# Performance work log

Hardware: AMD Instinct MI355X
Metric: run time of the kernel (lower is better)

## Reference

```python
import math
import jax, jax.numpy as jnp
from jax import lax

D_MODEL = 1024
BATCH = 16
SEQ = 2048
DEPTH = 2

GRID_W = 64
CTX_LEN = 256
ROPE_THETA = 10000.0
NORM_EPS = 1e-6
SUBLN_EPS = 1e-5
LN_EPS = 1e-5
Q_BLOCK = 128

A_GROUPS = 8
A_WIDTH = D_MODEL // 2
A_GROUP_DIM = A_WIDTH // A_GROUPS
A_CHUNK = 128

B_HEADS = 4
B_HEAD_DIM = 64
B_V_DIM = 2 * B_HEAD_DIM
B_WIDTH = B_HEADS * B_V_DIM
B_QK = B_HEADS * 2 * B_HEAD_DIM

EVEN_IN = 3 * A_WIDTH + 2 * B_QK + 2 * B_WIDTH
EVEN_MIX = A_WIDTH + B_WIDTH
EVEN_SPLITS = (A_WIDTH, 2 * A_WIDTH, 3 * A_WIDTH, 3 * A_WIDTH + B_QK,
               3 * A_WIDTH + 2 * B_QK, 3 * A_WIDTH + 2 * B_QK + B_WIDTH)

C_HEADS = 8
C_NOPE = 128
C_ROPE = 64
C_V = 128
C_Q_RANK = 256
C_KV_RANK = 128
C_WIDTH = C_HEADS * C_V
ODD_IN = C_Q_RANK + C_KV_RANK + C_ROPE + C_WIDTH
ODD_SPLITS = (C_Q_RANK, C_Q_RANK + C_KV_RANK, C_Q_RANK + C_KV_RANK + C_ROPE)

N_EVEN = (DEPTH + 1) // 2
N_ODD = DEPTH // 2


F32 = jnp.float32


def rms_norm(x, w, eps=NORM_EPS):
    xf = x.astype(F32)
    y = xf * lax.rsqrt(jnp.mean(xf * xf, axis=-1, keepdims=True) + eps)
    return (y * w.astype(F32)).astype(x.dtype)


def layer_norm(x, w, b, eps=LN_EPS):
    xf = x.astype(F32)
    mu = jnp.mean(xf, axis=-1, keepdims=True)
    xc = xf - mu
    y = xc * lax.rsqrt(jnp.mean(xc * xc, axis=-1, keepdims=True) + eps)
    return (y * w.astype(F32) + b.astype(F32)).astype(x.dtype)


def adaln_terms(cond, w_ada, b_ada):
    m = jax.nn.silu(cond) @ w_ada + b_ada
    return jnp.split(m, 3, axis=-1)


def axial_rope_tables(seq, dim):
    rows = seq // GRID_W
    row = jnp.repeat(jnp.arange(rows), GRID_W).astype(F32)
    col = jnp.tile(jnp.arange(GRID_W), rows).astype(F32)
    half = dim // 2
    inv = ROPE_THETA ** (-jnp.arange(0, half, 2, dtype=F32) / half)
    ang_r = row[:, None] * inv[None, :]
    ang_c = col[:, None] * inv[None, :]
    ang = jnp.concatenate([ang_r, ang_r, ang_c, ang_c], axis=-1)
    return jnp.cos(ang), jnp.sin(ang)


def apply_rope(x, cos, sin):
    extra = x.ndim - 3
    shp = (1, cos.shape[0]) + (1,) * extra + (cos.shape[1],)
    c = cos.reshape(shp)
    s = sin.reshape(shp)
    seg = x.reshape(x.shape[:-1] + (2, 2, x.shape[-1] // 4))
    rot = jnp.concatenate([-seg[..., 1:, :], seg[..., :1, :]], axis=-2).reshape(x.shape)
    return (x.astype(F32) * c + rot.astype(F32) * s).astype(x.dtype)


def sweep_query_blocks(fn, q):
    b, s = q.shape[0], q.shape[1]
    nb = s // Q_BLOCK
    qb = jnp.moveaxis(q.reshape((b, nb, Q_BLOCK) + q.shape[2:]), 1, 0)
    ob = lax.map(fn, qb)
    return jnp.moveaxis(ob, 0, 1).reshape((b, s) + ob.shape[3:])


def spatial_gating(u, v, w_s, b_s, ln_w, ln_b):
    bsz, length, _ = v.shape
    vn = layer_norm(v, ln_w, ln_b)
    vc = vn.reshape(bsz, length // A_CHUNK, A_CHUNK, A_GROUPS, A_GROUP_DIM)
    mixed = jnp.einsum('gpq,bnqgd->bnpgd', w_s, vc) + b_s.T[None, None, :, :, None]
    return u * mixed.reshape(bsz, length, A_WIDTH)


def diff_attn_core(q, k, v, lam):
    s = jnp.einsum('bqhmd,bkhmd->bhmqk', q, k).astype(F32) * (B_HEAD_DIM ** -0.5)
    p = jax.nn.softmax(s, axis=-1)
    a = p[:, :, 0] - lam * p[:, :, 1]
    return jnp.einsum('bhqk,bkhd->bqhd', a.astype(v.dtype), v)


def mla_core(q, k, v):
    s = jnp.einsum('bqhd,bkhd->bhqk', q, k).astype(F32) * ((C_NOPE + C_ROPE) ** -0.5)
    p = jax.nn.softmax(s, axis=-1)
    return jnp.einsum('bhqk,bkhd->bqhd', p.astype(v.dtype), v)


def even_mixer(xl, xc, need_ctx, li, w_in, w_s, b_s, ln_w, ln_b, lq1, lk1, lq2, lk2, subln_w, w_out):
    bsz, seq, _ = xl.shape
    clen = xc.shape[1]
    cos, sin = axial_rope_tables(seq, B_HEAD_DIM)
    lam_init = 0.8 - 0.6 * math.exp(-0.3 * li)
    lam = (jnp.exp(jnp.sum(lq1.astype(F32) * lk1.astype(F32)))
           - jnp.exp(jnp.sum(lq2.astype(F32) * lk2.astype(F32))) + lam_init)

    au_l, av_l, az_l, bq_l, bk_l, bv_l, bz_l = jnp.split(xl @ w_in, EVEN_SPLITS, axis=-1)
    au_c, av_c, az_c, bq_c, bk_c, bv_c, bz_c = jnp.split(xc @ w_in, EVEN_SPLITS, axis=-1)

    def a_branch(u, v, z):
        return spatial_gating(jax.nn.gelu(u, approximate=False), jax.nn.gelu(v, approximate=False),
                              w_s, b_s, ln_w, ln_b) * jax.nn.silu(z)

    def b_post(o, z, length):
        o = rms_norm(o, subln_w, SUBLN_EPS) * (1.0 - lam_init)
        return o.reshape(bsz, length, B_WIDTH) * jax.nn.silu(z)

    qk_shape_l = (bsz, seq, B_HEADS, 2, B_HEAD_DIM)
    qk_shape_c = (bsz, clen, B_HEADS, 2, B_HEAD_DIM)
    q_l = apply_rope(bq_l.reshape(qk_shape_l), cos, sin)
    k_l = apply_rope(bk_l.reshape(qk_shape_l), cos, sin)
    v_l = bv_l.reshape(bsz, seq, B_HEADS, B_V_DIM)
    k_c = bk_c.reshape(qk_shape_c)
    v_c = bv_c.reshape(bsz, clen, B_HEADS, B_V_DIM)
    k_all = jnp.concatenate([k_c, k_l], axis=1)
    v_all = jnp.concatenate([v_c, v_l], axis=1)

    ob_l = sweep_query_blocks(lambda qb: diff_attn_core(qb, k_all, v_all, lam), q_l)
    out_l = jnp.concatenate([a_branch(au_l, av_l, az_l), b_post(ob_l, bz_l, seq)], axis=-1) @ w_out

    out_c = None
    if need_ctx:
        q_c = bq_c.reshape(qk_shape_c)
        ob_c = diff_attn_core(q_c, k_c, v_c, lam)
        out_c = jnp.concatenate([a_branch(au_c, av_c, az_c), b_post(ob_c, bz_c, clen)], axis=-1) @ w_out
    return out_l, out_c


def odd_mixer(xl, xc, need_ctx, w_in, q_norm_w, wq_b, kv_norm_w, wkv_b, w_out):
    bsz, seq, _ = xl.shape
    clen = xc.shape[1]
    cos, sin = axial_rope_tables(seq, C_ROPE)

    cq_l, ckv_l, kr_l, z_l = jnp.split(xl @ w_in, ODD_SPLITS, axis=-1)
    cq_c, ckv_c, kr_c, z_c = jnp.split(xc @ w_in, ODD_SPLITS, axis=-1)

    def queries(cq, length):
        q = (rms_norm(cq, q_norm_w) @ wq_b).reshape(bsz, length, C_HEADS, C_NOPE + C_ROPE)
        return q[..., :C_NOPE], q[..., C_NOPE:]

    def keys_values(ckv, k_rope, length):
        kv = (rms_norm(ckv, kv_norm_w) @ wkv_b).reshape(bsz, length, C_HEADS, C_NOPE + C_V)
        k_rope_h = jnp.broadcast_to(k_rope[:, :, None, :], (bsz, length, C_HEADS, C_ROPE))
        return jnp.concatenate([kv[..., :C_NOPE], k_rope_h], axis=-1), kv[..., C_NOPE:]

    qn_l, qr_l = queries(cq_l, seq)
    q_l = jnp.concatenate([qn_l, apply_rope(qr_l, cos, sin)], axis=-1)
    kr_l_rot = apply_rope(kr_l[:, :, None, :], cos, sin)[:, :, 0, :]
    k_l, v_l = keys_values(ckv_l, kr_l_rot, seq)
    k_c, v_c = keys_values(ckv_c, kr_c, clen)
    k_all = jnp.concatenate([k_c, k_l], axis=1)
    v_all = jnp.concatenate([v_c, v_l], axis=1)

    o_l = sweep_query_blocks(lambda qb: mla_core(qb, k_all, v_all), q_l)
    out_l = (o_l.reshape(bsz, seq, C_WIDTH) * jax.nn.silu(z_l)) @ w_out

    out_c = None
    if need_ctx:
        qn_c, qr_c = queries(cq_c, clen)
        q_c = jnp.concatenate([qn_c, qr_c], axis=-1)
        o_c = mla_core(q_c, k_c, v_c)
        out_c = (o_c.reshape(bsz, clen, C_WIDTH) * jax.nn.silu(z_c)) @ w_out
    return out_l, out_c


def setup_inputs(seed: int = 0) -> dict:
    key = jax.random.key(seed)
    ks = jax.random.split(key, 32)
    nrm = jax.random.normal
    D = D_MODEL
    return {
        'x': nrm(ks[0], (BATCH, SEQ, D), F32),
        'c': nrm(ks[1], (BATCH, D), F32),
        'ctx': nrm(ks[2], (BATCH, CTX_LEN, D), F32),
        'c_ctx': nrm(ks[3], (D,), F32),
        'norm_w': 1.0 + 0.02 * nrm(ks[4], (DEPTH, D), F32),
        'ada_w': 0.5 * D ** -0.5 * nrm(ks[5], (DEPTH, D, 3 * D), F32),
        'ada_b': 0.01 * nrm(ks[6], (DEPTH, 3 * D), F32),
        'even_w_in': D ** -0.5 * nrm(ks[7], (N_EVEN, D, EVEN_IN), F32),
        'a_ws': A_CHUNK ** -0.5 * nrm(ks[8], (N_EVEN, A_GROUPS, A_CHUNK, A_CHUNK), F32),
        'a_bs': 1.0 + 0.02 * nrm(ks[9], (N_EVEN, A_GROUPS, A_CHUNK), F32),
        'a_ln_w': 1.0 + 0.02 * nrm(ks[10], (N_EVEN, A_WIDTH), F32),
        'a_ln_b': 0.01 * nrm(ks[11], (N_EVEN, A_WIDTH), F32),
        'b_lq1': 0.1 * nrm(ks[12], (N_EVEN, B_HEAD_DIM), F32),
        'b_lk1': 0.1 * nrm(ks[13], (N_EVEN, B_HEAD_DIM), F32),
        'b_lq2': 0.1 * nrm(ks[14], (N_EVEN, B_HEAD_DIM), F32),
        'b_lk2': 0.1 * nrm(ks[15], (N_EVEN, B_HEAD_DIM), F32),
        'b_subln_w': 1.0 + 0.02 * nrm(ks[16], (N_EVEN, B_V_DIM), F32),
        'even_w_out': EVEN_MIX ** -0.5 * nrm(ks[17], (N_EVEN, EVEN_MIX, D), F32),
        'odd_w_in': D ** -0.5 * nrm(ks[18], (N_ODD, D, ODD_IN), F32),
        'c_q_norm_w': 1.0 + 0.02 * nrm(ks[19], (N_ODD, C_Q_RANK), F32),
        'c_wq_b': C_Q_RANK ** -0.5 * nrm(ks[20], (N_ODD, C_Q_RANK, C_HEADS * (C_NOPE + C_ROPE)), F32),
        'c_kv_norm_w': 1.0 + 0.02 * nrm(ks[21], (N_ODD, C_KV_RANK), F32),
        'c_wkv_b': C_KV_RANK ** -0.5 * nrm(ks[22], (N_ODD, C_KV_RANK, C_HEADS * (C_NOPE + C_V)), F32),
        'odd_w_out': C_WIDTH ** -0.5 * nrm(ks[23], (N_ODD, C_WIDTH, D), F32),
        'final_w': 1.0 + 0.02 * nrm(ks[24], (D,), F32),
    }


def reference(x, c, ctx, c_ctx, norm_w, ada_w, ada_b, even_w_in, a_ws, a_bs, a_ln_w, a_ln_b,
              b_lq1, b_lk1, b_lq2, b_lk2, b_subln_w, even_w_out, odd_w_in, c_q_norm_w, c_wq_b,
              c_kv_norm_w, c_wkv_b, odd_w_out, final_w):
    h_lat, h_ctx = x, ctx
    for li in range(DEPTH):
        need_ctx = li < DEPTH - 1
        shift_l, scale_l, gate_l = adaln_terms(c, ada_w[li], ada_b[li])
        shift_c, scale_c, gate_c = adaln_terms(c_ctx, ada_w[li], ada_b[li])
        xl = rms_norm(h_lat, norm_w[li]) * (1.0 + scale_l[:, None, :]) + shift_l[:, None, :]
        xc = rms_norm(h_ctx, norm_w[li]) * (1.0 + scale_c) + shift_c
        if li % 2 == 0:
            e = li // 2
            out_l, out_c = even_mixer(xl, xc, need_ctx, li, even_w_in[e], a_ws[e], a_bs[e],
                                      a_ln_w[e], a_ln_b[e], b_lq1[e], b_lk1[e], b_lq2[e], b_lk2[e],
                                      b_subln_w[e], even_w_out[e])
        else:
            o = li // 2
            out_l, out_c = odd_mixer(xl, xc, need_ctx, odd_w_in[o], c_q_norm_w[o], c_wq_b[o],
                                     c_kv_norm_w[o], c_wkv_b[o], odd_w_out[o])
        h_lat = h_lat + gate_l[:, None, :] * out_l
        if need_ctx:
            h_ctx = h_ctx + gate_c * out_c
    return rms_norm(h_lat, final_w)
```

## Files before the change

### kernel.hip

```cpp
#include <hip/hip_runtime.h>
#include <hip/hip_cooperative_groups.h>
#include <cstdio>
namespace cg = cooperative_groups;

#ifndef ATT_SD0
#define ATT_SD0 2
#endif
#ifndef ONE_LAUNCH
#define ONE_LAUNCH 1
#endif

typedef unsigned short bf16_t;
typedef short bf16x8 __attribute__((ext_vector_type(8)));
typedef short s16x4 __attribute__((ext_vector_type(4)));
typedef float f32x16 __attribute__((ext_vector_type(16)));
typedef float f32x4 __attribute__((ext_vector_type(4)));
typedef unsigned u32x4 __attribute__((ext_vector_type(4)));
typedef unsigned u32x2 __attribute__((ext_vector_type(2)));
#define DEVI __device__ __forceinline__
#define SBAR() __builtin_amdgcn_sched_barrier(0)
DEVI int tidx(int wv) { int l; asm volatile("v_mbcnt_lo_u32_b32 %0, -1, 0\n\tv_mbcnt_hi_u32_b32 %0, -1, %0" : "=v"(l)); return (wv << 6) | l; }

constexpr int NLAT = 32768, NCTX = 4096, NTOK = 36864, KVL = 2304;
constexpr int LDS_BYTES = 147456, LDS_SS = 139264;
// ... 721 lines not shown
  PBAR();
  if (g == 1) PBAR();
  for (int j = 0; j < NT; j += 2) {
    SBAR(); if (j + 2 < NT) KDMA((j + 2) * 64, 0); VDMA(j * 64, 0); SBAR();
    qkt<KW, NQ, QL>(pB0, pB1, K_lds + SHM_K, qr, kcol0, r32, hi, ql);
    if (j > 0) pv_d0(o, vb0 + SHM_V, pa0, pa1, pa2, pa3);
    if (g == 1) VMW();
    PBAR(); SBAR();
    partialSM<SCID>(pA0, pA1, m_reg, mn, al); RESC(al); finishSM(pA0, pA1, al, l_reg, pa0, pa1, pa2, pa3);
    if (g == 0) VMW();
    PBAR(); SBAR();
    if (j + 3 < NT) KDMA((j + 3) * 64, 1);
    VDMA((j + 1) * 64, 1); SBAR();
    if (j + 2 < NT) qkt<KW, NQ, QL>(pA0, pA1, K_lds, qr, kcol0, r32, hi, ql);
    pv_d0(o, vb0, pa0, pa1, pa2, pa3);
    if (g == 1) VMW();
    PBAR(); SBAR();
    partialSM<SCID>(pB0, pB1, m_reg, mn, al); RESC(al); finishSM(pB0, pB1, al, l_reg, pa0, pa1, pa2, pa3);
    if (g == 0) VMW();
    PBAR(); SBAR();
  }
  pv_d0(o, vb0 + SHM_V, pa0, pa1, pa2, pa3);
  if (g == 0) PBAR();
  __syncthreads();
  l_out = l_reg;
#undef KDMA
#undef VDMA
#undef VMW
#undef PBAR
#undef RESC
}

DEVI void gated_rows_out(const char* stg, int lane, const bf16_t* __restrict__ gate, int gld, bf16_t* __restrict__ out, int old) {
#pragma unroll
  for (int i = 0; i < 8; ++i) {
    const int c = lane + 64 * i, row = c >> 4, ch = c & 15;
    const u32x4 sv = *reinterpret_cast<const u32x4*>(stg + row * 272 + ch * 16);
    const u32x4 gv = *reinterpret_cast<const u32x4*>(gate + (size_t)row * gld + ch * 8);
    u32x4 ov;
#pragma unroll
    for (int e = 0; e < 4; ++e) ov[e] = cvtpk(bflo(sv[e]) * bflo(gv[e]), bfhi(sv[e]) * bfhi(gv[e]));
    *reinterpret_cast<u32x4*>(out + (size_t)row * old + ch * 8) = ov;
  }
}

DEVI void attn0_item(int wv, const Params& p, int token0, int b, int h, int nkeys, char* lds) {
  const int tid = tidx(wv), wid = tid >> 6, lane = tid & 63, r32 = lane & 31, hi = lane >> 5, m = wid >> 2, wl = wid & 3;
  const bf16_t* Q0 = (const bf16_t*)(p.ws + OFF_Q0); const bf16_t* K0 = (const bf16_t*)(p.ws + OFF_K0); const bf16_t* V0 = (const bf16_t*)(p.ws + OFF_V0);
  const bf16_t* ZB = (const bf16_t*)(p.ws + OFF_ZB); bf16_t* MIX = (bf16_t*)(p.ws + OFF_MIX);
  const bf16_t* Qw = Q0 + (size_t)(token0 + wl * 32 + r32) * 512 + h * 128 + m * 64 + hi * 8;
  const size_t kvo = (size_t)(b * 4 + h) * KVL * 128;
  f32x16 o[4]; float l;
  attn_core_pp<128, 4, 0, 0>(wv, Qw, K0 + kvo, V0 + kvo, m * 64, nkeys >> 6, lds, o, l);
  float* li_l = (float*)(lds + 32768 + 2 * 64 * 272) + wid * 64;
  if (hi == 0) li_l[r32] = l;
  asm volatile("s_waitcnt lgkmcnt(0)" ::: "memory");
  float rli[16];
#pragma unroll
  for (int r = 0; r < 16; ++r) rli[r] = __builtin_amdgcn_rcpf(li_l[crow(r, hi)]);
  float t1 = p.b_lq1[lane] * p.b_lk1[lane], t2 = p.b_lq2[lane] * p.b_lk2[lane];
  t1 = wave_sum(t1); t2 = wave_sum(t2);
  const float lam = __expf(t1) - __expf(t2) + 0.2f;
  __syncthreads();
  float* xch = (float*)lds;
  if (m == 1) {
#pragma unroll
    for (int r = 0; r < 16; ++r)
#pragma unroll
      for (int d0 = 0; d0 < 4; ++d0) xch[(wl * 32 + crow(r, hi)) * 128 + d0 * 32 + r32] = o[d0][r] * rli[r];
  }
  __syncthreads();
  if (m == 0) {
    char* stg = lds + 69632 + wl * 8704;
    float sw4[4];
#pragma unroll
    for (int d0 = 0; d0 < 4; ++d0) sw4[d0] = p.b_subln_w[d0 * 32 + r32];
#pragma unroll
    for (int r = 0; r < 16; ++r) {
      const int row = wl * 32 + crow(r, hi); const int token = token0 + row;
      float a[4], ss = 0.f;
#pragma unroll
      for (int d0 = 0; d0 < 4; ++d0) { a[d0] = o[d0][r] * rli[r] - lam * xch[row * 128 + d0 * 32 + r32]; ss += a[d0] * a[d0]; }
      ss = xsum<1>(ss); ss = xsum<2>(ss); ss = xsum<4>(ss); ss = xsum<8>(ss); ss = xsum<16>(ss);
      const float rstd = rsqrtf(ss * (1.f / 128.f) + 1e-5f) * 0.8f;
#pragma unroll
      for (int d0 = 0; d0 < 4; ++d0) *reinterpret_cast<bf16_t*>(stg + crow(r, hi) * 272 + (d0 * 32 + r32) * 2) = f2bf(a[d0] * rstd * sw4[d0]);
    }
    asm volatile("s_waitcnt lgkmcnt(0)" ::: "memory");
    const size_t t0 = (size_t)(token0 + wl * 32);
    gated_rows_out(stg, lane, ZB + t0 * 512 + h * 128, 512, MIX + t0 * 1024 + 512 + h * 128, 1024);
  }
  __syncthreads();
}

DEVI void attn1_item(int wv, const Params& p, int b, int h, int qb, char* lds) {
  const int tid = tidx(wv), wid = tid >> 6, lane = tid & 63, r32 = lane & 31, hi = lane >> 5;
  const bf16_t* Q1 = (const bf16_t*)(p.ws + OFF_Q1); const bf16_t* K1 = (const bf16_t*)(p.ws + OFF_K1); const bf16_t* V1 = (const bf16_t*)(p.ws + OFF_V1);
  const bf16_t* Z1 = (const bf16_t*)(p.ws + OFF_Z1); bf16_t* MIX = (bf16_t*)(p.ws + OFF_MIX);
  const int token0 = b * 2048 + qb * 256;
  const bf16_t* Qw = Q1 + (size_t)(token0 + wid * 32 + r32) * 1536 + h * 192 + hi * 8;
  f32x16 o[4]; float l;
  attn_core_pp<192, 12, 1, 4>(wv, Qw, K1 + (size_t)(b * 8 + h) * KVL * 192, V1 + (size_t)(b * 8 + h) * KVL * 128, 0, KVL / 64, lds, o, l);
  float* li_l = (float*)(lds + 32768 + 2 * 64 * 400) + wid * 64;
  if (hi == 0) li_l[r32] = l;
  asm volatile("s_waitcnt lgkmcnt(0)" ::: "memory");
  char* stg = lds + wid * 8704;
#pragma unroll
  for (int r = 0; r < 16; ++r) {
    const int cr = crow(r, hi); const float rl = __builtin_amdgcn_rcpf(li_l[cr]);
#pragma unroll
    for (int d0 = 0; d0 < 4; ++d0) *reinterpret_cast<bf16_t*>(stg + cr * 272 + (d0 * 32 + r32) * 2) = f2bf(o[d0][r] * rl);
  }
  asm volatile("s_waitcnt lgkmcnt(0)" ::: "memory");
  const size_t t0 = (size_t)(token0 + wid * 32);
  gated_rows_out(stg, lane, Z1 + t0 * 1024 + h * 128, 1024, MIX + t0 * 1024 + h * 128, 1024);
  __syncthreads();
}

DEVI void abranch_item(int wv, const Params& p, int ci, char* lds) {
  const int tid = tidx(wv), wid = tid >> 6, lane = tid & 63, r32 = lane & 31, hi = lane >> 5;
  const bf16_t* GV = (const bf16_t*)(p.ws + OFF_GV); const bf16_t* U = (const bf16_t*)(p.ws + OFF_U); const bf16_t* ZA = (const bf16_t*)(p.ws + OFF_ZA);
  const bf16_t* WSB = (const bf16_t*)(p.ws + OFF_WSB); bf16_t* MIX = (bf16_t*)(p.ws + OFF_MIX);
  const int t0 = ci * 128;
  bf16_t* vnT = (bf16_t*)lds;
  {
    const int pos = tid >> 2, cp = tid & 3;
    const bf16_t* g = GV + (size_t)(t0 + pos) * 512;
    float s = 0.f, q = 0.f;
#pragma unroll 4
    for (int i = 0; i < 16; ++i) {
      const bf16x8 raw = *reinterpret_cast<const bf16x8*>(g + (i * 4 + cp) * 8);
#pragma unroll
      for (int e = 0; e < 8; ++e) { const float xv = bf2f((bf16_t)raw[e]); s += xv; q += xv * xv; }
    }
    s = xsum<1>(s); s = xsum<2>(s); q = xsum<1>(q); q = xsum<2>(q);
    const float mu = s * (1.f / 512.f);
    const float rstd = rsqrtf(fmaxf(q * (1.f / 512.f) - mu * mu, 0.f) + 1e-5f);
#pragma unroll 2
    for (int i = 0; i < 16; ++i) {
      const int c0 = (i * 4 + cp) * 8;
      const bf16x8 raw = *reinterpret_cast<const bf16x8*>(g + c0);
      const f32x4 w0 = *reinterpret_cast<const f32x4*>(p.a_ln_w + c0), w1 = *reinterpret_cast<const f32x4*>(p.a_ln_w + c0 + 4);
      const f32x4 b0 = *reinterpret_cast<const f32x4*>(p.a_ln_b + c0), b1 = *reinterpret_cast<const f32x4*>(p.a_ln_b + c0 + 4);
#pragma unroll
      for (int e = 0; e < 8; ++e) {
        const float wv = e < 4 ? w0[e & 3] : w1[e & 3], bv = e < 4 ? b0[e & 3] : b1[e & 3];
        vnT[(c0 + e) * 136 + pos] = f2bf((bf2f((bf16_t)raw[e]) - mu) * rstd * wv + bv);
      }
    }
  }
  __syncthreads();
  const int g8 = wid;
  const bf16_t* Wg = WSB + g8 * 128 * 128;
  for (int pb = 0; pb < 4; ++pb) {
    f32x16 acc[2];
#pragma unroll
    for (int r = 0; r < 16; ++r) { acc[0][r] = 0.f; acc[1][r] = 0.f; }
#pragma unroll
    for (int ks = 0; ks < 8; ++ks) {
      const bf16x8 bw = *reinterpret_cast<const bf16x8*>(Wg + (pb * 32 + r32) * 128 + ks * 16 + hi * 8);
#pragma unroll
      for (int db = 0; db < 2; ++db) {
        const bf16x8 a = *reinterpret_cast<const bf16x8*>(vnT + (g8 * 64 + db * 32 + r32) * 136 + ks * 16 + hi * 8);
        acc[db] = __builtin_amdgcn_mfma_f32_32x32x16_bf16(a, bw, acc[db], 0, 0, 0);
      }
    }
    const int token = t0 + pb * 32 + r32; const float bias = p.a_bs[g8 * 128 + pb * 32 + r32];
#pragma unroll
    for (int db = 0; db < 2; ++db)
#pragma unroll
      for (int rg = 0; rg < 4; ++rg) {
        const int c = g8 * 64 + db * 32 + rg * 8 + hi * 4;
        const u32x2 u2 = *reinterpret_cast<const u32x2*>(U + (size_t)token * 512 + c), z2 = *reinterpret_cast<const u32x2*>(ZA + (size_t)token * 512 + c);
        const float o0 = bflo(u2[0]) * (acc[db][rg * 4 + 0] + bias) * bflo(z2[0]), o1 = bfhi(u2[0]) * (acc[db][rg * 4 + 1] + bias) * bfhi(z2[0]);
        const float o2 = bflo(u2[1]) * (acc[db][rg * 4 + 2] + bias) * bflo(z2[1]), o3 = bfhi(u2[1]) * (acc[db][rg * 4 + 3] + bias) * bfhi(z2[1]);
        u32x2 pk = {cvtpk(o0, o1), cvtpk(o2, o3)};
        *reinterpret_cast<u32x2*>(MIX + (size_t)token * 1024 + c) = pk;
      }
  }
  __syncthreads();
}

DEVI void tr_tile(int wv, const float* __restrict__ src, bf16_t* __restrict__ dst, int K, int N, int tilesN, const float* __restrict__ scale, int t, char* lds) {
  const int tid = tidx(wv);
  const int k0 = (t / tilesN) * 64, n0 = (t % tilesN) * 64;
  const int kr = tid >> 3, ng = (tid & 7) * 8;
  f32x4 v0 = {0.f, 0.f, 0.f, 0.f}, v1 = {0.f, 0.f, 0.f, 0.f};
  if (n0 + ng < N) { const float* s = src + (size_t)(k0 + kr) * N + n0 + ng; v0 = *reinterpret_cast<const f32x4*>(s); v1 = *reinterpret_cast<const f32x4*>(s + 4); }
  const float scv = scale ? scale[k0 + kr] : 1.f;
  bf16_t* tl = (bf16_t*)lds;
#pragma unroll
  for (int e = 0; e < 4; ++e) { tl[(ng + e) * 72 + kr] = f2bf(v0[e] * scv); tl[(ng + 4 + e) * 72 + kr] = f2bf(v1[e] * scv); }
  __syncthreads();
  const int n = tid >> 3, kc = (tid & 7) * 8;
  *reinterpret_cast<bf16x8*>(dst + (size_t)(n0 + n) * K + k0 + kc) = *reinterpret_cast<const bf16x8*>(tl + n * 72 + kc);
}

DEVI void phase0(int wv, const Params& p, char* lds) {
  const int tid = tidx(wv);
  constexpr int N_ADA = 192, N_TR = 1952, N_WS = 16;
  for (int it = blockIdx.x; it < N_ADA + N_TR + N_WS + 1; it += gridDim.x) {
    if (it < N_ADA) {
      const int li = it / 96, chunk = it % 96;
      float* sc = (float*)lds;
      for (int idx = tid; idx < 17 * 1024; idx += 512) { const int r = idx >> 10, k = idx & 1023; const float xv = r < 16 ? p.c[r * 1024 + k] : p.c_ctx[k]; sc[idx] = xv / (1.f + expf(-xv)); }
      __syncthreads();
      const int col = tid & 31, kp = tid >> 5;
      const float* w = p.ada_w + (size_t)li * 1024 * 3072 + chunk * 32 + col;
      float acc[17];
#pragma unroll
      for (int r = 0; r < 17; ++r) acc[r] = 0.f;
#pragma unroll 8
      for (int k = kp * 64; k < kp * 64 + 64; ++k) {
        const float wv = w[(size_t)k * 3072];
#pragma unroll
        for (int r = 0; r < 17; ++r) acc[r] += sc[r * 1024 + k] * wv;
      }
      float* red = (float*)(lds + 17 * 1024 * 4);
#pragma unroll
      for (int r = 0; r < 17; ++r) red[(kp * 17 + r) * 32 + col] = acc[r];
      __syncthreads();
      float* ada = (float*)(p.ws + OFF_ADA);
      for (int idx = tid; idx < 544; idx += 512) {
        const int r = idx >> 5, cc = idx & 31; float s = 0.f;
        for (int k2 = 0; k2 < 16; ++k2) s += red[(k2 * 17 + r) * 32 + cc];
        ada[(size_t)(li * 17 + r) * 3072 + chunk * 32 + cc] = s + p.ada_b[li * 3072 + chunk * 32 + cc];
      }
    } else if (it < N_ADA + N_TR) {
      int t = it - N_ADA;
      if (t < 896) tr_tile(wv, p.even_w_in, (bf16_t*)(p.ws + OFF_W0IN), 1024, 3584, 56, nullptr, t, lds);
      else if (t < 1152) tr_tile(wv, p.even_w_out, (bf16_t*)(p.ws + OFF_W0OUT), 1024, 1024, 16, nullptr, t - 896, lds);
      else if (t < 1536) tr_tile(wv, p.odd_w_in, (bf16_t*)(p.ws + OFF_W1IN), 1024, 1472, 24, nullptr, t - 1152, lds);
      else if (t < 1632) tr_tile(wv, p.c_wq_b, (bf16_t*)(p.ws + OFF_WQ), 256, 1536, 24, p.c_q_norm_w, t - 1536, lds);
      else if (t < 1696) tr_tile(wv, p.c_wkv_b, (bf16_t*)(p.ws + OFF_WKV), 128, 2048, 32, p.c_kv_norm_w, t - 1632, lds);
      else tr_tile(wv, p.odd_w_out, (bf16_t*)(p.ws + OFF_W1OUT), 1024, 1024, 16, nullptr, t - 1696, lds);
    } else if (it < N_ADA + N_TR + N_WS) {
      const int base = (it - N_ADA - N_TR) * 8192 + tid * 16;
      bf16_t* dst = (bf16_t*)(p.ws + OFF_WSB) + base; const float* s = p.a_ws + base;
#pragma unroll
      for (int q = 0; q < 2; ++q) {
        const f32x4 a = *reinterpret_cast<const f32x4*>(s + q * 8), b = *reinterpret_cast<const f32x4*>(s + q * 8 + 4);
        u32x4 w = {cvtpk(a[0], a[1]), cvtpk(a[2], a[3]), cvtpk(b[0], b[1]), cvtpk(b[2], b[3])};
        *reinterpret_cast<u32x4*>(dst + q * 8) = w;
      }
    } else {
      float2* tab = (float2*)(p.ws + OFF_ROPE);
      for (int e = tid; e < 1024; e += 512) {
        const int pos = e >> 4, j = e & 15;
        const float inv = exp2f(-(float)j * (13.287712379549449f / 16.f));
        const float ang = (float)pos * inv;
        const float nrev = rintf(ang * 0.15915494309189535f);
        float rr = fmaf(-nrev, 6.2831855f, ang); rr = fmaf(-nrev, -1.7484555e-7f, rr);
        tab[e] = make_float2(__cosf(rr), __sinf(rr));
      }
    }
    __syncthreads();
  }
}

template <bool RES>
DEVI void norm_mod(int wv, const float* src_lat, const float* src_ctx, const float* __restrict__ nw, const float* __restrict__ ada, bf16_t* X,
                   int row_lo, int row_hi, int vb, int nvb, const float* __restrict__ ada_prev = nullptr, float* hdst_lat = nullptr, float* hdst_ctx = nullptr) {
  const int tid_ = tidx(wv); const int wid = tid_ >> 6, lane = tid_ & 63;
  for (int row0 = row_lo + (vb * 8 + wid) * 2; row0 < row_hi; row0 += nvb * 16) {
    f32x4 v[2][4]; u32x2 ov[2][4]; float ss[2];
#pragma unroll
    for (int q = 0; q < 2; ++q) {
      const int row = row0 + q;
      const float* src = row < NLAT ? src_lat + (size_t)row * 1024 : src_ctx + (size_t)(row - NLAT) * 1024;
      ss[q] = 0.f;
#pragma unroll
      for (int i = 0; i < 4; ++i) {
        v[q][i] = *reinterpret_cast<const f32x4*>(src + i * 256 + lane * 4);
        if constexpr (RES) ov[q][i] = *reinterpret_cast<const u32x2*>(X + (size_t)row * 1024 + i * 256 + lane * 4);
      }
    }
    if constexpr (RES) {
#pragma unroll
      for (int q = 0; q < 2; ++q) {
        const int row = row0 + q;
        const float* gp = ada_prev + (row < NLAT ? (row >> 11) : 16) * 3072 + 2048;
        float* hd = row < NLAT ? hdst_lat + (size_t)row * 1024 : hdst_ctx + (size_t)(row - NLAT) * 1024;
#pragma unroll
        for (int i = 0; i < 4; ++i) {
          const int c = i * 256 + lane * 4;
          const f32x4 g = *reinterpret_cast<const f32x4*>(gp + c);
          v[q][i][0] += g[0] * bflo(ov[q][i][0]); v[q][i][1] += g[1] * bfhi(ov[q][i][0]); v[q][i][2] += g[2] * bflo(ov[q][i][1]); v[q][i][3] += g[3] * bfhi(ov[q][i][1]);
          *reinterpret_cast<f32x4*>(hd + c) = v[q][i];
        }
      }
    }
#pragma unroll
    for (int q = 0; q < 2; ++q) {
#pragma unroll
      for (int i = 0; i < 4; ++i) ss[q] += v[q][i][0] * v[q][i][0] + v[q][i][1] * v[q][i][1] + v[q][i][2] * v[q][i][2] + v[q][i][3] * v[q][i][3];
      ss[q] = wave_sum(ss[q]);
    }
#pragma unroll
    for (int q = 0; q < 2; ++q) {
      const int row = row0 + q;
      const float* ad = ada + (row < NLAT ? (row >> 11) : 16) * 3072;
      const float r = rsqrtf(ss[q] * (1.f / 1024.f) + 1e-6f);
#pragma unroll
      for (int i = 0; i < 4; ++i) {
        const int c = i * 256 + lane * 4;
        const f32x4 w = *reinterpret_cast<const f32x4*>(nw + c), sh = *reinterpret_cast<const f32x4*>(ad + c), scl = *reinterpret_cast<const f32x4*>(ad + 1024 + c);
        float o[4];
#pragma unroll
        for (int e = 0; e < 4; ++e) o[e] = v[q][i][e] * r * w[e] * (1.f + scl[e]) + sh[e];
        u32x2 pk = {cvtpk(o[0], o[1]), cvtpk(o[2], o[3])};
        *reinterpret_cast<u32x2*>(X + (size_t)row * 1024 + c) = pk;
      }
    }
  }
}

DEVI void final_norm(int wv, float* out, const float* __restrict__ fw, const bf16_t* __restrict__ O1, const float* __restrict__ ada1) {
  const int tid_ = tidx(wv); const int wid = tid_ >> 6, lane = tid_ & 63;
  for (int row0 = (blockIdx.x * 8 + wid) * 2; row0 < NLAT; row0 += gridDim.x * 16) {
    f32x4 v[2][4]; u32x2 ov[2][4]; float ss[2];
#pragma unroll
    for (int q = 0; q < 2; ++q) {
      ss[q] = 0.f;
#pragma unroll
      for (int i = 0; i < 4; ++i) {
        v[q][i] = *reinterpret_cast<const f32x4*>(out + (size_t)(row0 + q) * 1024 + i * 256 + lane * 4);
        ov[q][i] = *reinterpret_cast<const u32x2*>(O1 + (size_t)(row0 + q) * 1024 + i * 256 + lane * 4);
      }
    }
#pragma unroll
    for (int q = 0; q < 2; ++q) {
      const float* gp = ada1 + ((row0 + q) >> 11) * 3072 + 2048;
#pragma unroll
      for (int i = 0; i < 4; ++i) {
        const f32x4 g = *reinterpret_cast<const f32x4*>(gp + i * 256 + lane * 4);
        v[q][i][0] += g[0] * bflo(ov[q][i][0]); v[q][i][1] += g[1] * bfhi(ov[q][i][0]); v[q][i][2] += g[2] * bflo(ov[q][i][1]); v[q][i][3] += g[3] * bfhi(ov[q][i][1]);
        ss[q] += v[q][i][0] * v[q][i][0] + v[q][i][1] * v[q][i][1] + v[q][i][2] * v[q][i][2] + v[q][i][3] * v[q][i][3];
      }
      ss[q] = wave_sum(ss[q]);
    }
#pragma unroll
    for (int q = 0; q < 2; ++q) {
      const float r = rsqrtf(ss[q] * (1.f / 1024.f) + 1e-6f);
#pragma unroll
      for (int i = 0; i < 4; ++i) {
        const int c = i * 256 + lane * 4;
        const f32x4 w = *reinterpret_cast<const f32x4*>(fw + c);
        *reinterpret_cast<f32x4*>(out + (size_t)(row0 + q) * 1024 + c) = v[q][i] * r * w;
      }
    }
  }
}

typedef const __attribute__((address_space(4))) Params* KArgP;
DEVI void run_phase(int wv, KArgP pp, int ph, char* lds) {
#if defined(__HIP_DEVICE_COMPILE__)
  asm volatile("" : "+s"(pp));
  char* ws = pp->ws;
  const float2* rope = (const float2*)(ws + OFF_ROPE);
  const float* ada0 = (const float*)(ws + OFF_ADA); const float* ada1 = ada0 + 17 * 3072;
  bf16_t* X = (bf16_t*)(ws + OFF_X); bf16_t* MIX = (bf16_t*)(ws + OFF_MIX);
  const int G = gridDim.x, B = blockIdx.x;
  PG8_LAS unsigned char* ldsp = (PG8_LAS unsigned char*)lds;
  switch (ph) {
    case 0: { const Params p = *pp; phase0(wv, p, lds); } break;
    case 1: norm_mod<false>(wv, pp->x, pp->ctx, pp->norm_w, ada0, X, 0, NTOK, B, G); break;
    case 2: {
      EpiL0In epi{(bf16_t*)(ws + OFF_U), (bf16_t*)(ws + OFF_GV), (bf16_t*)(ws + OFF_ZA), (bf16_t*)(ws + OFF_ZB), (bf16_t*)(ws + OFF_Q0), (bf16_t*)(ws + OFF_K0), (bf16_t*)(ws + OFF_V0), rope};
      gemm_phase(wv, ldsp, X, (const bf16_t*)(ws + OFF_W0IN), 1024, Sched{14, 144 * 14, 144 * 14, 0, 0}, epi);
    } break;
    case 3: { const Params p = *pp;
      for (int it = B; it < 1024 + 288 + 128; it += G) {
        if (it < 1024) {
          const int xcd = it & 7, slot = (it >> 3) & 31, rd = it >> 8;
          const int bh = rd * 16 + xcd * 2 + (slot >> 4), qb = slot & 15, b = bh >> 2, h = bh & 3;
          attn0_item(wv, p, b * 2048 + qb * 128, b, h, KVL, lds);
        } else if (it < 1024 + 288) abranch_item(wv, p, it - 1024, lds);
        else { const int i2 = it - 1312; const int b = i2 >> 3, h = (i2 >> 1) & 3, qb = i2 & 1; attn0_item(wv, p, NLAT + b * 256 + qb * 128, b, h, 256, lds); }
      }
    } break;
    case 4: {
      EpiPlain epi{X};
      gemm_phase(wv, ldsp, MIX, (const bf16_t*)(ws + OFF_W0OUT), 1024, Sched{4, 144 * 4, 144 * 4, 0, 0}, epi);
    } break;
    case 5: {
      if (B >= G - 16) {
        const int cp = B - (G - 16);
        norm_mod<true>(wv, pp->x, pp->ctx, pp->norm_w + 1024, ada1, X, NLAT + cp * 256, NLAT + cp * 256 + 256, 0, 1, ada0, pp->out, (float*)(ws + OFF_H1C));
        asm volatile("s_waitcnt vmcnt(0)" ::: "memory"); __syncthreads();
        EpiL1In epi{(bf16_t*)(ws + OFF_CQ), (bf16_t*)(ws + OFF_CKV), (bf16_t*)(ws + OFF_K1), (bf16_t*)(ws + OFF_Z1), (float*)(ws + OFF_RQ), (float*)(ws + OFF_RKV), rope, (float*)(lds + LDS_SS)};
        gemm_phase(wv, ldsp, X, (const bf16_t*)(ws + OFF_W1IN), 1024, Sched{6, 0, 16, 128, 1, G - 16}, epi);
      } else norm_mod<true>(wv, pp->x, pp->ctx, pp->norm_w + 1024, ada1, X, 0, NLAT, B, G - 16, ada0, pp->out, (float*)(ws + OFF_H1C));
    } break;
    case 6: {
      EpiL1In epi{(bf16_t*)(ws + OFF_CQ), (bf16_t*)(ws + OFF_CKV), (bf16_t*)(ws + OFF_K1), (bf16_t*)(ws + OFF_Z1), (float*)(ws + OFF_RQ), (float*)(ws + OFF_RKV), rope, (float*)(lds + LDS_SS)};
      gemm_phase(wv, ldsp, X, (const bf16_t*)(ws + OFF_W1IN), 1024, Sched{6, 768, 768, 128, 1}, epi);
    } break;
    case 7: {
      EpiQ eq{(bf16_t*)(ws + OFF_Q1), (const float*)(ws + OFF_RQ), rope};
      EpiKV ek{(bf16_t*)(ws + OFF_K1), (bf16_t*)(ws + OFF_V1), (const float*)(ws + OFF_RKV)};
      gemm_phase(wv, ldsp, (const bf16_t*)(ws + OFF_CQ), (const bf16_t*)(ws + OFF_WQ), 256, Sched{6, 768, 768, 0, 0}, eq);
      gemm_phase(wv, ldsp, (const bf16_t*)(ws + OFF_CKV), (const bf16_t*)(ws + OFF_WKV), 128, Sched{8, 1152, 1152, 0, 0}, ek);
    } break;
    case 8: { const Params p = *pp;
      for (int it = B; it < 1024; it += G) {
        const int xcd = it & 7, slot = (it >> 3) & 31, rd = it >> 8;
        const int bh = rd * 32 + xcd * 4 + (slot >> 3), qb = slot & 7;
        attn1_item(wv, p, bh >> 3, bh & 7, qb, lds);
      }
    } break;
    case 9: {
      EpiPlain epi{X};
      gemm_phase(wv, ldsp, MIX, (const bf16_t*)(ws + OFF_W1OUT), 1024, Sched{4, 128 * 4, 128 * 4, 0, 0}, epi);
    } break;
    case 10: final_norm(wv, pp->out, pp->final_w, X, ada1); break;
  }
#endif
}


#define XB_TMO      128
#define XB_XCNT(j)  (256  + 64 * (j))
#define XB_XSUB(j)  (1280 + 64 * (j))
#define XB_XGEN(j)  (2304 + 64 * (j))
#define XB_TOP      3328
#define XB_TOPGEN   3392
#define XCD_BAR_WORDS 3456
#define XB_SPIN_CAP (1u << 18)
#define LAS __attribute__((address_space(3)))
DEVI unsigned xb_ld(unsigned* p) { return __hip_atomic_load(p, __ATOMIC_RELAXED, __HIP_MEMORY_SCOPE_AGENT); }
DEVI unsigned xb_add(unsigned* p, unsigned v) { return __hip_atomic_fetch_add(p, v, __ATOMIC_RELAXED, __HIP_MEMORY_SCOPE_AGENT); }
DEVI unsigned xb_xcc_id() { return (unsigned)__builtin_amdgcn_s_getreg((3 << 11) | 20) & 0xFu; }
#define XB_SPIN(cond, bar) do { unsigned _sp = 0; while (cond) { __builtin_amdgcn_s_sleep(1); \
    if ((++_sp & 255u) == 0u) { if (xb_ld(&(bar)[XB_TMO])) break; if (_sp > XB_SPIN_CAP) { atomicAdd(&(bar)[XB_TMO], 1u); break; } } } } while (0)
struct XcdBarrier { unsigned* bar; unsigned x; volatile LAS unsigned* st; };
DEVI XcdBarrier xcd_barrier_post(int wv, unsigned* bar, volatile LAS unsigned* st) {
  XcdBarrier b; b.bar = bar; b.x = xb_xcc_id(); b.st = st;
  if (tidx(wv) == 0) (void)xb_add(&bar[XB_XCNT(b.x)], 1u);
  return b;
}
DEVI void xcd_barrier_complete(unsigned* bar, unsigned x, unsigned& nloc, unsigned& nx) {
  const unsigned G = gridDim.x * gridDim.y * gridDim.z;
  unsigned sum, cnt, mine, sp = 0u;
  for (;;) {
    sum = 0u; cnt = 0u; mine = 0u;
#pragma unroll
    for (unsigned j = 0; j < 16; ++j) { const unsigned c = xb_ld(&bar[XB_XCNT(j)]); sum += c; cnt += (c > 0u) ? 1u : 0u; mine = (j == x) ? c : mine; }
    if (sum == G) break;
    __builtin_amdgcn_s_sleep(1);
    if ((++sp & 255u) == 0u) { if (xb_ld(&bar[XB_TMO])) break; if (sp > XB_SPIN_CAP) { atomicAdd(&bar[XB_TMO], 1u); break; } }
  }
  nloc = mine > 0u ? mine : 1u; nx = cnt > 0u ? cnt : 1u;
}
DEVI void xcd_barrier(int wv, const XcdBarrier& b) {
  asm volatile("s_waitcnt vmcnt(0)" ::: "memory");
  __syncthreads();
  if (tidx(wv) == 0) {
    unsigned* bar = b.bar;
    __builtin_amdgcn_s_waitcnt(0);
    unsigned nloc = b.st[0], nx = b.st[1];
    if (nloc == 0u) { xcd_barrier_complete(bar, b.x, nloc, nx); b.st[0] = nloc; b.st[1] = nx; }
    const unsigned old = xb_add(&bar[XB_XSUB(b.x)], 1u);
    const unsigned gen = old / nloc;
    if (old + 1u == (gen + 1u) * nloc) {
      __builtin_amdgcn_fence(__ATOMIC_RELEASE, "agent");
      asm volatile("s_waitcnt vmcnt(0)" ::: "memory");
      const unsigned og = xb_add(&bar[XB_TOP], 1u);
      const unsigned tg = og / nx;
      if (og + 1u == (tg + 1u) * nx) xb_add(&bar[XB_TOPGEN], 1u);
      else XB_SPIN(xb_ld(&bar[XB_TOPGEN]) == tg, bar);
      __builtin_amdgcn_fence(__ATOMIC_ACQUIRE, "agent");
      xb_add(&bar[XB_XGEN(b.x)], 1u);
      asm volatile("s_waitcnt vmcnt(0)" ::: "memory");
    } else {
      XB_SPIN(xb_ld(&bar[XB_XGEN(b.x)]) == gen, bar);
      __builtin_amdgcn_fence(__ATOMIC_ACQUIRE, "agent");
      asm volatile("s_waitcnt vmcnt(0)" ::: "memory");
    }
  }
  __syncthreads();
}

extern __shared__ __attribute__((aligned(16))) char g_lds[];

constexpr int LDS_XB = 143360;
__global__ void __launch_bounds__(512) mega(Params p) {
  cg::grid_group grid = cg::this_grid();
  if (p.ph_hi > 64) grid.sync();
  const int wv = __builtin_amdgcn_readfirstlane((int)threadIdx.x >> 6);
  volatile LAS unsigned* xst = (volatile LAS unsigned*)(g_lds + LDS_XB);
  if (tidx(wv) == 0) { xst[0] = 0u; xst[1] = 0u; }
  __syncthreads();
  (void)xcd_barrier_post(wv, (unsigned*)(p.ws + OFF_BAR), xst);
#define GRID_BARRIER() do { KArgP _pp = (KArgP)__builtin_amdgcn_kernarg_segment_ptr(); asm volatile("" : "+s"(_pp)); \
    XcdBarrier _xb; _xb.bar = (unsigned*)(_pp->ws + OFF_BAR); _xb.x = xb_xcc_id(); _xb.st = (volatile LAS unsigned*)(g_lds + LDS_XB); xcd_barrier(wv, _xb); } while (0)
  for (int ph = p.ph_lo; ph < p.ph_hi; ++ph) {
    run_phase(wv, (KArgP)__builtin_amdgcn_kernarg_segment_ptr(), ph, g_lds);
#ifdef PROBE_PH
    if (ph == PROBE_PH) { GRID_BARRIER(); run_phase(wv, (KArgP)__builtin_amdgcn_kernarg_segment_ptr(), ph, g_lds); }
#endif
    if (ph + 1 < p.ph_hi) GRID_BARRIER();
// ... 35 lines not shown
```

Baseline: 1.824 ms.

## Stage spatial-gate output through LDS, widen weight transpose tiles, use nontemporal streams

The spatial-gating epilogue now keeps all MFMA accumulators, writes the biased results to LDS, and then does fully coalesced 16-byte loads of U/ZA and stores of MIX instead of scattered 8-byte accesses. The phase-0 weight transpose processes four 64-wide column tiles per iteration, cutting the tile count fourfold. The residual/norm and final-norm passes switch the fp32 stream loads and stores to nontemporal hints to reduce cache pollution. These cost higher register pressure from the 8 live accumulators and more LDS use, and the nontemporal hints may hurt if the data is reread soon.

```diff
diff --git a/kernel.hip b/kernel.hip
--- a/kernel.hip
+++ b/kernel.hip
@@ -897,53 +897,76 @@
   __syncthreads();
   const int g8 = wid;
   const bf16_t* Wg = WSB + g8 * 128 * 128;
+  f32x16 acc[4][2];
+#pragma unroll
   for (int pb = 0; pb < 4; ++pb) {
-    f32x16 acc[2];
-#pragma unroll
-    for (int r = 0; r < 16; ++r) { acc[0][r] = 0.f; acc[1][r] = 0.f; }
+#pragma unroll
+    for (int r = 0; r < 16; ++r) { acc[pb][0][r] = 0.f; acc[pb][1][r] = 0.f; }
 #pragma unroll
     for (int ks = 0; ks < 8; ++ks) {
       const bf16x8 bw = *reinterpret_cast<const bf16x8*>(Wg + (pb * 32 + r32) * 128 + ks * 16 + hi * 8);
 #pragma unroll
       for (int db = 0; db < 2; ++db) {
         const bf16x8 a = *reinterpret_cast<const bf16x8*>(vnT + (g8 * 64 + db * 32 + r32) * 136 + ks * 16 + hi * 8);
-        acc[db] = __builtin_amdgcn_mfma_f32_32x32x16_bf16(a, bw, acc[db], 0, 0, 0);
-      }
-    }
-    const int token = t0 + pb * 32 + r32; const float bias = p.a_bs[g8 * 128 + pb * 32 + r32];
+        acc[pb][db] = __builtin_amdgcn_mfma_f32_32x32x16_bf16(a, bw, acc[pb][db], 0, 0, 0);
+      }
+    }
+  }
+  asm volatile("s_waitcnt lgkmcnt(0)" ::: "memory");
+  char* stg = (char*)vnT + (size_t)g8 * 64 * 272;
+#pragma unroll
+  for (int pb = 0; pb < 4; ++pb) {
+    const float bias = p.a_bs[g8 * 128 + pb * 32 + r32];
 #pragma unroll
     for (int db = 0; db < 2; ++db)
 #pragma unroll
       for (int rg = 0; rg < 4; ++rg) {
-        const int c = g8 * 64 + db * 32 + rg * 8 + hi * 4;
-        const u32x2 u2 = *reinterpret_cast<const u32x2*>(U + (size_t)token * 512 + c), z2 = *reinterpret_cast<const u32x2*>(ZA + (size_t)token * 512 + c);
-        const float o0 = bflo(u2[0]) * (acc[db][rg * 4 + 0] + bias) * bflo(z2[0]), o1 = bfhi(u2[0]) * (acc[db][rg * 4 + 1] + bias) * bfhi(z2[0]);
-        const float o2 = bflo(u2[1]) * (acc[db][rg * 4 + 2] + bias) * bflo(z2[1]), o3 = bfhi(u2[1]) * (acc[db][rg * 4 + 3] + bias) * bfhi(z2[1]);
-        u32x2 pk = {cvtpk(o0, o1), cvtpk(o2, o3)};
-        *reinterpret_cast<u32x2*>(MIX + (size_t)token * 1024 + c) = pk;
-      }
+        u32x2 pk = {cvtpk(acc[pb][db][rg * 4 + 0] + bias, acc[pb][db][rg * 4 + 1] + bias), cvtpk(acc[pb][db][rg * 4 + 2] + bias, acc[pb][db][rg * 4 + 3] + bias)};
+        *reinterpret_cast<u32x2*>(stg + (pb * 32 + r32) * 136 + (db * 32 + rg * 8 + hi * 4) * 2) = pk;
+      }
+  }
+  asm volatile("s_waitcnt lgkmcnt(0)" ::: "memory");
+#pragma unroll 4
+  for (int i = 0; i < 16; ++i) {
+    const int c = lane + 64 * i, row = c >> 3, ch = c & 7;
+    const u32x2 s0 = *reinterpret_cast<const u32x2*>(stg + row * 136 + ch * 16), s1 = *reinterpret_cast<const u32x2*>(stg + row * 136 + ch * 16 + 8);
+    const size_t gi = (size_t)(t0 + row) * 512 + g8 * 64 + ch * 8;
+    const u32x4 uv = *reinterpret_cast<const u32x4*>(U + gi), zv = *reinterpret_cast<const u32x4*>(ZA + gi);
+    const unsigned sv[4] = {s0[0], s0[1], s1[0], s1[1]};
+    u32x4 ov;
+#pragma unroll
+    for (int e = 0; e < 4; ++e) ov[e] = cvtpk(bflo(uv[e]) * bflo(sv[e]) * bflo(zv[e]), bfhi(uv[e]) * bfhi(sv[e]) * bfhi(zv[e]));
+    *reinterpret_cast<u32x4*>(MIX + (size_t)(t0 + row) * 1024 + g8 * 64 + ch * 8) = ov;
   }
   __syncthreads();
 }
 
-DEVI void tr_tile(int wv, const float* __restrict__ src, bf16_t* __restrict__ dst, int K, int N, int tilesN, const float* __restrict__ scale, int t, char* lds) {
+DEVI void tr_tile(int wv, const float* __restrict__ src, bf16_t* __restrict__ dst, int K, int N, int tilesN4, const float* __restrict__ scale, int t, char* lds) {
   const int tid = tidx(wv);
-  const int k0 = (t / tilesN) * 64, n0 = (t % tilesN) * 64;
+  const int k0 = (t / tilesN4) * 64, n0 = (t % tilesN4) * 256;
   const int kr = tid >> 3, ng = (tid & 7) * 8;
-  f32x4 v0 = {0.f, 0.f, 0.f, 0.f}, v1 = {0.f, 0.f, 0.f, 0.f};
-  if (n0 + ng < N) { const float* s = src + (size_t)(k0 + kr) * N + n0 + ng; v0 = *reinterpret_cast<const f32x4*>(s); v1 = *reinterpret_cast<const f32x4*>(s + 4); }
+  f32x4 v0[4], v1[4];
+#pragma unroll
+  for (int u = 0; u < 4; ++u) {
+    v0[u] = (f32x4){0.f, 0.f, 0.f, 0.f}; v1[u] = v0[u];
+    if (n0 + u * 64 + ng < N) { const float* s = src + (size_t)(k0 + kr) * N + n0 + u * 64 + ng; v0[u] = *reinterpret_cast<const f32x4*>(s); v1[u] = *reinterpret_cast<const f32x4*>(s + 4); }
+  }
   const float scv = scale ? scale[k0 + kr] : 1.f;
   bf16_t* tl = (bf16_t*)lds;
 #pragma unroll
-  for (int e = 0; e < 4; ++e) { tl[(ng + e) * 72 + kr] = f2bf(v0[e] * scv); tl[(ng + 4 + e) * 72 + kr] = f2bf(v1[e] * scv); }
+  for (int u = 0; u < 4; ++u)
+#pragma unroll
+    for (int e = 0; e < 4; ++e) { tl[u * 4608 + (ng + e) * 72 + kr] = f2bf(v0[u][e] * scv); tl[u * 4608 + (ng + 4 + e) * 72 + kr] = f2bf(v1[u][e] * scv); }
   __syncthreads();
   const int n = tid >> 3, kc = (tid & 7) * 8;
-  *reinterpret_cast<bf16x8*>(dst + (size_t)(n0 + n) * K + k0 + kc) = *reinterpret_cast<const bf16x8*>(tl + n * 72 + kc);
+#pragma unroll
+  for (int u = 0; u < 4; ++u)
+    *reinterpret_cast<bf16x8*>(dst + (size_t)(n0 + u * 64 + n) * K + k0 + kc) = *reinterpret_cast<const bf16x8*>(tl + u * 4608 + n * 72 + kc);
 }
 
 DEVI void phase0(int wv, const Params& p, char* lds) {
   const int tid = tidx(wv);
-  constexpr int N_ADA = 192, N_TR = 1952, N_WS = 16;
+  constexpr int N_ADA = 192, N_TR = 488, N_WS = 16;
   for (int it = blockIdx.x; it < N_ADA + N_TR + N_WS + 1; it += gridDim.x) {
     if (it < N_ADA) {
       const int li = it / 96, chunk = it % 96;
@@ -973,12 +996,12 @@
       }
     } else if (it < N_ADA + N_TR) {
       int t = it - N_ADA;
-      if (t < 896) tr_tile(wv, p.even_w_in, (bf16_t*)(p.ws + OFF_W0IN), 1024, 3584, 56, nullptr, t, lds);
-      else if (t < 1152) tr_tile(wv, p.even_w_out, (bf16_t*)(p.ws + OFF_W0OUT), 1024, 1024, 16, nullptr, t - 896, lds);
-      else if (t < 1536) tr_tile(wv, p.odd_w_in, (bf16_t*)(p.ws + OFF_W1IN), 1024, 1472, 24, nullptr, t - 1152, lds);
-      else if (t < 1632) tr_tile(wv, p.c_wq_b, (bf16_t*)(p.ws + OFF_WQ), 256, 1536, 24, p.c_q_norm_w, t - 1536, lds);
-      else if (t < 1696) tr_tile(wv, p.c_wkv_b, (bf16_t*)(p.ws + OFF_WKV), 128, 2048, 32, p.c_kv_norm_w, t - 1632, lds);
-      else tr_tile(wv, p.odd_w_out, (bf16_t*)(p.ws + OFF_W1OUT), 1024, 1024, 16, nullptr, t - 1696, lds);
+      if (t < 224) tr_tile(wv, p.even_w_in, (bf16_t*)(p.ws + OFF_W0IN), 1024, 3584, 14, nullptr, t, lds);
+      else if (t < 288) tr_tile(wv, p.even_w_out, (bf16_t*)(p.ws + OFF_W0OUT), 1024, 1024, 4, nullptr, t - 224, lds);
+      else if (t < 384) tr_tile(wv, p.odd_w_in, (bf16_t*)(p.ws + OFF_W1IN), 1024, 1472, 6, nullptr, t - 288, lds);
+      else if (t < 408) tr_tile(wv, p.c_wq_b, (bf16_t*)(p.ws + OFF_WQ), 256, 1536, 6, p.c_q_norm_w, t - 384, lds);
+      else if (t < 424) tr_tile(wv, p.c_wkv_b, (bf16_t*)(p.ws + OFF_WKV), 128, 2048, 8, p.c_kv_norm_w, t - 408, lds);
+      else tr_tile(wv, p.odd_w_out, (bf16_t*)(p.ws + OFF_W1OUT), 1024, 1024, 4, nullptr, t - 424, lds);
     } else if (it < N_ADA + N_TR + N_WS) {
       const int base = (it - N_ADA - N_TR) * 8192 + tid * 16;
       bf16_t* dst = (bf16_t*)(p.ws + OFF_WSB) + base; const float* s = p.a_ws + base;
@@ -1016,7 +1039,7 @@
       ss[q] = 0.f;
 #pragma unroll
       for (int i = 0; i < 4; ++i) {
-        v[q][i] = *reinterpret_cast<const f32x4*>(src + i * 256 + lane * 4);
+        v[q][i] = __builtin_nontemporal_load(reinterpret_cast<const f32x4*>(src + i * 256 + lane * 4));
         if constexpr (RES) ov[q][i] = *reinterpret_cast<const u32x2*>(X + (size_t)row * 1024 + i * 256 + lane * 4);
       }
     }
@@ -1031,7 +1054,7 @@
           const int c = i * 256 + lane * 4;
           const f32x4 g = *reinterpret_cast<const f32x4*>(gp + c);
           v[q][i][0] += g[0] * bflo(ov[q][i][0]); v[q][i][1] += g[1] * bfhi(ov[q][i][0]); v[q][i][2] += g[2] * bflo(ov[q][i][1]); v[q][i][3] += g[3] * bfhi(ov[q][i][1]);
-          *reinterpret_cast<f32x4*>(hd + c) = v[q][i];
+          __builtin_nontemporal_store(v[q][i], reinterpret_cast<f32x4*>(hd + c));
         }
       }
     }
@@ -1069,7 +1092,7 @@
       ss[q] = 0.f;
 #pragma unroll
       for (int i = 0; i < 4; ++i) {
-        v[q][i] = *reinterpret_cast<const f32x4*>(out + (size_t)(row0 + q) * 1024 + i * 256 + lane * 4);
+        v[q][i] = __builtin_nontemporal_load(reinterpret_cast<const f32x4*>(out + (size_t)(row0 + q) * 1024 + i * 256 + lane * 4));
         ov[q][i] = *reinterpret_cast<const u32x2*>(O1 + (size_t)(row0 + q) * 1024 + i * 256 + lane * 4);
       }
     }
@@ -1091,7 +1114,7 @@
       for (int i = 0; i < 4; ++i) {
         const int c = i * 256 + lane * 4;
         const f32x4 w = *reinterpret_cast<const f32x4*>(fw + c);
-        *reinterpret_cast<f32x4*>(out + (size_t)(row0 + q) * 1024 + c) = v[q][i] * r * w;
+        __builtin_nontemporal_store(v[q][i] * r * w, reinterpret_cast<f32x4*>(out + (size_t)(row0 + q) * 1024 + c));
       }
     }
   }
```

Result: faster. 1.759 ms (-3.5%).
